# Optimization experiments

Measured on AMD Instinct MI355X. Metric: run time of the kernel, lower is better.

The kernel has to match this reference:

```python
import math
import jax, jax.numpy as jnp
from jax import lax
import numpy as np

D_MODEL = 1024
BATCH = 4
SEQ = 4096
DEPTH = 4

N_MIXERS = 2
N_NSA_LAYERS = (DEPTH + 1) // 2
N_DIFF_LAYERS = DEPTH // 2
HEAD_DIM = 64
ROPE_DIM = HEAD_DIM // 4
ROPE_THETA = 500000.0
NSA_HEADS = D_MODEL // HEAD_DIM
NSA_GROUPS = 4
NSA_HPG = NSA_HEADS // NSA_GROUPS
CMP_BLOCK = 32
CMP_STRIDE = 16
CMP_HIDDEN = 2 * HEAD_DIM
SEL_BLOCK = 64
SEL_TOPK = 16
WINDOW = 512
NSA_Q_CHUNK = 64
NSA_Q_W = NSA_HEADS * HEAD_DIM
NSA_KV_W = NSA_GROUPS * HEAD_DIM
NSA_IN = NSA_Q_W + 6 * NSA_KV_W + 3 * NSA_HEADS
DIFF_HEADS = D_MODEL // (2 * HEAD_DIM)
DIFF_V_DIM = 2 * HEAD_DIM
DIFF_W = DIFF_HEADS * 2 * HEAD_DIM
DIFF_IN = 3 * DIFF_W
ATT_BLOCK = 128
D_FF = 4 * D_MODEL
EPS = 1e-6
NEG_INF = -1e30
SEL_FORCE = 1e6


def rms_norm(x, g):
    xf = x.astype(jnp.float32)
    y = xf * lax.rsqrt(jnp.mean(xf * xf, axis=-1, keepdims=True) + EPS)
    return (y * g.astype(jnp.float32)).astype(x.dtype)


def rope_tables(positions):
    inv = ROPE_THETA ** (-jnp.arange(0, ROPE_DIM, 2, dtype=jnp.float32) / ROPE_DIM)
    ang = positions.astype(jnp.float32)[..., None] * inv
    return jnp.cos(ang), jnp.sin(ang)


def apply_partial_rope(x, cos, sin):
    half = ROPE_DIM // 2
    shape = cos.shape[:2] + (1,) * (x.ndim - 3) + cos.shape[-1:]
    c = cos.reshape(shape)
    s = sin.reshape(shape)
    x1 = x[..., :half].astype(jnp.float32)
    x2 = x[..., half:ROPE_DIM].astype(jnp.float32)
    rot = jnp.concatenate([x1 * c - x2 * s, x2 * c + x1 * s], axis=-1).astype(x.dtype)
    return jnp.concatenate([rot, x[..., ROPE_DIM:]], axis=-1)


def masked_softmax(s, mask):
    return jax.nn.softmax(jnp.where(mask, s, NEG_INF), axis=-1) * mask


def compress_blocks(blk, pe, w1, w2):
    B, NC = blk.shape[:2]
    z = (blk + pe[:, None, :]).transpose(0, 1, 3, 2, 4).reshape(B, NC, NSA_GROUPS, CMP_BLOCK * HEAD_DIM)
    return jax.nn.silu(z @ w1) @ w2


def nsa_mixer(h, cos, sin, w_in, b_gate, q_gain, k_gain, pe_k, w_ck1, w_ck2, pe_v, w_cv1, w_cv2, w_out):
    B, S, _ = h.shape
    G, HPG, dh = NSA_GROUPS, NSA_HPG, HEAD_DIM
    scale = 1.0 / math.sqrt(dh)
    sizes = [NSA_Q_W] + [NSA_KV_W] * 6 + [3 * NSA_HEADS]
    q, kc, vc, ks, vs, kw, vw, gl = jnp.split(h @ w_in, list(np.cumsum(sizes)[:-1]), axis=-1)
    q = rms_norm(q.reshape(B, S, NSA_HEADS, dh), q_gain)
    q_rot = apply_partial_rope(q, cos, sin)
    q_cmp = q.reshape(B, S, G, HPG, dh).transpose(0, 2, 3, 1, 4)
    q_rot = q_rot.reshape(B, S, G, HPG, dh).transpose(0, 2, 3, 1, 4)
    gates = jax.nn.sigmoid(gl.astype(jnp.float32) + b_gate.astype(jnp.float32)).reshape(B, S, NSA_HEADS, 3)

    n_cmp = (S - CMP_BLOCK) // CMP_STRIDE + 1
    idx = jnp.arange(n_cmp)[:, None] * CMP_STRIDE + jnp.arange(CMP_BLOCK)[None, :]
    kc = kc.reshape(B, S, G, dh)
    vc = vc.reshape(B, S, G, dh)
    k_cmp = rms_norm(compress_blocks(kc[:, idx], pe_k, w_ck1, w_ck2), k_gain[0]).transpose(0, 2, 1, 3)
    v_cmp = compress_blocks(vc[:, idx], pe_v, w_cv1, w_cv2).transpose(0, 2, 1, 3)
    cmp_start = jnp.arange(n_cmp) * CMP_STRIDE
    cmp_end = cmp_start + CMP_BLOCK - 1
    n_sel = S // SEL_BLOCK
    top_n = min(SEL_TOPK, n_sel)
    sel_start = jnp.arange(n_sel) * SEL_BLOCK
    overlap = ((cmp_start[:, None] <= sel_start[None, :] + SEL_BLOCK - 1)
               & (cmp_end[:, None] >= sel_start[None, :])).astype(jnp.float32)

    ks = apply_partial_rope(rms_norm(ks.reshape(B, S, G, dh), k_gain[1]), cos, sin)
    ks_blk = ks.transpose(0, 2, 1, 3).reshape(B, G, n_sel, SEL_BLOCK, dh)
    vs_blk = vs.reshape(B, S, G, dh).transpose(0, 2, 1, 3).reshape(B, G, n_sel, SEL_BLOCK, dh)
    kw = apply_partial_rope(rms_norm(kw.reshape(B, S, G, dh), k_gain[2]), cos, sin)
    pad = ((0, 0), (0, 0), (WINDOW, 0), (0, 0))
    kw_pad = jnp.pad(kw.transpose(0, 2, 1, 3), pad)
    vw_pad = jnp.pad(vw.reshape(B, S, G, dh).transpose(0, 2, 1, 3), pad)
    b_idx = jnp.arange(B)[:, None, None, None]
    g_idx = jnp.arange(G)[None, :, None, None]
    blk_ids = jnp.arange(n_sel)
    QC = NSA_Q_CHUNK

    def chunk(ci):
        s0 = ci * QC
        t = s0 + jnp.arange(QC)
        qc_ = lax.dynamic_slice_in_dim(q_cmp, s0, QC, axis=3)
        qr_ = lax.dynamic_slice_in_dim(q_rot, s0, QC, axis=3)
        sc = jnp.einsum('bghqd,bgcd->bghqc', qc_, k_cmp).astype(jnp.float32) * scale
        pc = masked_softmax(sc, cmp_end[None, :] <= t[:, None])
        o_cmp = jnp.einsum('bghqc,bgcd->bghqd', pc.astype(v_cmp.dtype), v_cmp)
        imp = jnp.einsum('bghqc,cs->bgqs', pc, overlap)
        bt = (t // SEL_BLOCK)[:, None]
        valid = blk_ids[None, :] <= bt
        forced = (blk_ids[None, :] == 0) | (blk_ids[None, :] == bt) | (blk_ids[None, :] == bt - 1)
        imp = jnp.where(forced, SEL_FORCE, jnp.where(valid, imp, -1.0))
        _, sel = lax.top_k(imp, top_n)
        kg = ks_blk[b_idx, g_idx, sel]
        vg = vs_blk[b_idx, g_idx, sel]
        ss = jnp.einsum('bghqd,bgqnld->bghqnl', qr_, kg).astype(jnp.float32) * scale
        tok = sel[..., None] * SEL_BLOCK + jnp.arange(SEL_BLOCK)
        ms = (tok <= t[:, None, None])[:, :, None]
        shp = ss.shape
        ps = masked_softmax(ss.reshape(shp[:4] + (top_n * SEL_BLOCK,)),
                            ms.reshape(ms.shape[:4] + (top_n * SEL_BLOCK,))).reshape(shp)
        o_sel = jnp.einsum('bghqnl,bgqnld->bghqd', ps.astype(vg.dtype), vg)
        kw_ = lax.dynamic_slice_in_dim(kw_pad, s0, WINDOW + QC, axis=2)
        vw_ = lax.dynamic_slice_in_dim(vw_pad, s0, WINDOW + QC, axis=2)
        kpos = s0 - WINDOW + jnp.arange(WINDOW + QC)
        mw = (kpos[None, :] <= t[:, None]) & (kpos[None, :] > t[:, None] - WINDOW) & (kpos[None, :] >= 0)
        sw = jnp.einsum('bghqd,bgkd->bghqk', qr_, kw_).astype(jnp.float32) * scale
        o_win = jnp.einsum('bghqk,bgkd->bghqd', masked_softmax(sw, mw).astype(vw_.dtype), vw_)
        g = lax.dynamic_slice_in_dim(gates, s0, QC, axis=1)
        g = g.reshape(B, QC, G, HPG, 3).transpose(0, 2, 3, 1, 4).astype(o_win.dtype)
        o = g[..., 0:1] * o_cmp + g[..., 1:2] * o_sel + g[..., 2:3] * o_win
        return o.transpose(0, 3, 1, 2, 4).reshape(B, QC, NSA_Q_W)

    outs = lax.map(chunk, jnp.arange(S // QC))
    return outs.transpose(1, 0, 2, 3).reshape(B, S, NSA_Q_W) @ w_out


def diff_mixer(h, cos, sin, layer_depth, w_in, q_gain, k_gain, lq1, lk1, lq2, lk2, subln_g, w_out):
    B, S, _ = h.shape
    dh = HEAD_DIM
    scale = 1.0 / math.sqrt(dh)
    q, k, v = jnp.split(h @ w_in, [DIFF_W, 2 * DIFF_W], axis=-1)
    q = apply_partial_rope(rms_norm(q.reshape(B, S, DIFF_HEADS, 2, dh), q_gain), cos, sin)
    k = apply_partial_rope(rms_norm(k.reshape(B, S, DIFF_HEADS, 2, dh), k_gain), cos, sin)
    q = q.transpose(0, 2, 3, 1, 4)
    k = k.transpose(0, 2, 3, 1, 4)
    v = v.reshape(B, S, DIFF_HEADS, DIFF_V_DIM).transpose(0, 2, 1, 3)
    lam_init = 0.8 - 0.6 * math.exp(-0.3 * (layer_depth - 1))
    lam = (jnp.exp(jnp.sum(lq1.astype(jnp.float32) * lk1.astype(jnp.float32)))
           - jnp.exp(jnp.sum(lq2.astype(jnp.float32) * lk2.astype(jnp.float32))) + lam_init)
    kpos = jnp.arange(S)

    def block(bi):
        s0 = bi * ATT_BLOCK
        qb = lax.dynamic_slice_in_dim(q, s0, ATT_BLOCK, axis=3)
        s = jnp.einsum('bhcqd,bhckd->bhcqk', qb, k).astype(jnp.float32) * scale
        t = s0 + jnp.arange(ATT_BLOCK)
        p = masked_softmax(s, kpos[None, :] <= t[:, None])
        a = p[:, :, 0] - lam * p[:, :, 1]
        o = jnp.einsum('bhqk,bhkd->bhqd', a.astype(v.dtype), v)
        o = rms_norm(o, subln_g) * (1.0 - lam_init)
        return o.transpose(0, 2, 1, 3).reshape(B, ATT_BLOCK, DIFF_W)

    outs = lax.map(block, jnp.arange(S // ATT_BLOCK))
    return outs.transpose(1, 0, 2, 3).reshape(B, S, DIFF_W) @ w_out


def setup_inputs(seed: int = 0) -> dict:
    key = jax.random.key(seed)
    ks = iter(jax.random.split(key, 32))
    D = D_MODEL

    def nrm(shape, scale):
        return jax.random.normal(next(ks), shape, jnp.float32) * scale

    def gain(shape):
        return 1.0 + nrm(shape, 0.02)

    x = nrm((BATCH, SEQ, D), 1.0)
    c = nrm((BATCH, D), 1.0)
    offsets = jax.random.randint(next(ks), (BATCH, 1), 0, 1024, dtype=jnp.int32)
    positions = (offsets + jnp.arange(SEQ, dtype=jnp.int32)[None, :]).astype(jnp.int32)
    NL, NDF = N_NSA_LAYERS, N_DIFF_LAYERS
    return {
        'x': x, 'c': c, 'positions': positions,
        'ln_mix_g': gain((DEPTH, D)), 'ln_mlp_g': gain((DEPTH, D)),
        'w_ada': nrm((DEPTH, D, 6 * D), D ** -0.5), 'b_ada': nrm((DEPTH, 6 * D), 0.01),
        'w_mlp_in': nrm((DEPTH, D, D_FF), D ** -0.5), 'w_mlp_out': nrm((DEPTH, D_FF, D), D_FF ** -0.5),
        'nsa_w_in': nrm((NL, D, NSA_IN), D ** -0.5), 'nsa_b_gate': nrm((NL, 3 * NSA_HEADS), 0.01),
        'nsa_q_gain': gain((NL, HEAD_DIM)), 'nsa_k_gain': gain((NL, 3, HEAD_DIM)),
        'nsa_pe_k': nrm((NL, CMP_BLOCK, HEAD_DIM), 0.1),
        'nsa_w_ck1': nrm((NL, CMP_BLOCK * HEAD_DIM, CMP_HIDDEN), (CMP_BLOCK * HEAD_DIM) ** -0.5),
        'nsa_w_ck2': nrm((NL, CMP_HIDDEN, HEAD_DIM), CMP_HIDDEN ** -0.5),
        'nsa_pe_v': nrm((NL, CMP_BLOCK, HEAD_DIM), 0.1),
        'nsa_w_cv1': nrm((NL, CMP_BLOCK * HEAD_DIM, CMP_HIDDEN), (CMP_BLOCK * HEAD_DIM) ** -0.5),
        'nsa_w_cv2': nrm((NL, CMP_HIDDEN, HEAD_DIM), CMP_HIDDEN ** -0.5),
        'nsa_w_out': nrm((NL, NSA_Q_W, D), NSA_Q_W ** -0.5),
        'diff_w_in': nrm((NDF, D, DIFF_IN), D ** -0.5),
        'diff_q_gain': gain((NDF, HEAD_DIM)), 'diff_k_gain': gain((NDF, HEAD_DIM)),
        'diff_lq1': nrm((NDF, HEAD_DIM), 0.1), 'diff_lk1': nrm((NDF, HEAD_DIM), 0.1),
        'diff_lq2': nrm((NDF, HEAD_DIM), 0.1), 'diff_lk2': nrm((NDF, HEAD_DIM), 0.1),
        'diff_subln_g': gain((NDF, DIFF_V_DIM)),
        'diff_w_out': nrm((NDF, DIFF_W, D), DIFF_W ** -0.5),
    }


def reference(x, c, positions, ln_mix_g, ln_mlp_g, w_ada, b_ada, w_mlp_in, w_mlp_out,
              nsa_w_in, nsa_b_gate, nsa_q_gain, nsa_k_gain, nsa_pe_k, nsa_w_ck1, nsa_w_ck2,
              nsa_pe_v, nsa_w_cv1, nsa_w_cv2, nsa_w_out,
              diff_w_in, diff_q_gain, diff_k_gain, diff_lq1, diff_lk1, diff_lq2, diff_lk2,
              diff_subln_g, diff_w_out):
# ... rest of the reference not shown
```

## Files before the change

kernel.hip:

```cpp
#include <hip/hip_runtime.h>
#include <hip/hip_cooperative_groups.h>
#include <hip/hip_bf16.h>
#include <cstdio>
#include <cstdint>
#include <cstring>
#include <utility>
namespace cg = cooperative_groups;

typedef unsigned short bf16_t;
typedef unsigned long long u64;

constexpr int D = 1024, NB = 4, S = 4096, T = NB * S, DFF = 4096;
constexpr int NSA_IN = 2608, NSA_P = 2816, DIFF_IN = 3072;
constexpr float EPS = 1e-6f;
constexpr float C2 = 0.125f * 1.4426950408889634f;
constexpr int NTHR = 512;
constexpr int LDS_BYTES = 147456;
constexpr unsigned long long REPEAT_MASK = 0ull;
constexpr int REPEAT_SUB = 0;

constexpr size_t MiB = 1u << 20;
constexpr size_t WS_CTL = 0, CTL_ZERO_BYTES = 1 * MiB;
constexpr int CW_BAR = 4096;
constexpr int MISC_OFF = LDS_BYTES - 64;
// ... 331 lines not shown
  const bf16*Qw=Qh+(rowbase+q0+wid*QBLK)*ldq;
  const bf16*Kh=Kh0+(rowbase+(long)t_lo*KVBLK)*ldkv,*Vh=Vh0+(rowbase+(long)t_lo*KVBLK)*ldkv;
  const unsigned lds0=(unsigned)(uintptr_t)shm;
  float*wsf=(float*)(shm+LDS_WS)+wid*64;
  const bf16*ksrc=Kh+(long)lane*ldkv+wid*8;
  const bf16*vsrc=Vh+(long)(16*(wid&3)+(lane>>2))*ldkv+(wid>>2)*32+(lane&3)*8;
  const unsigned kdst=lds0+LDS_K+wid*1024, vdst=lds0+LDS_V+wid*1024;
  #define DMA_K(t,slot) glds16(ksrc+(long)(t)*KVBLK*ldkv,(unsigned)__builtin_amdgcn_readfirstlane(kdst+(slot)))
  #define DMA_V(t,slot) glds16(vsrc+(long)(t)*KVBLK*ldkv,(unsigned)__builtin_amdgcn_readfirstlane(vdst+(slot)))
  const int vb0=(int)(lds0+LDS_V)+((lane>>4)&1)*32+(lane&3)*8+(4*hi+((lane&15)>>2))*64;
  const char*Kbase=shm+LDS_K; bf16x8 kf[8];
  const lds_cptr shm3=(lds_cptr)shm; const lds_cptr kp0=shm3+LDS_K+hi*1024+r32*16; const lds_cptr vp0=shm3+LDS_V+((lane>>4)&1)*32+(lane&3)*8+(4*hi+((lane&15)>>2))*64;
  const int NT=(q0+QB)/KVBLK-t_lo;
  DMA_K(0,0);DMA_V(0,0);DMA_K(1,SLOTB);
  bf16x8 qr[4];
  #pragma unroll
  for(int d0=0;d0<4;++d0)qr[d0]=*reinterpret_cast<const bf16x8*>(&Qw[(long)r32*ldq+d0*16+hi*8]);
  float mhat=0.f,l_reg=0.f;f32x16 o[2];o[0]=f32x16{};o[1]=f32x16{};f32x16 negm=f32x16{};asm volatile("":"+v"(negm));
  const int qrel=wid*QBLK+r32;
  unsigned long long msk=0ull; if(MODE==1) msk=selrow[q0+qrel];
  #define XMASK(P0,P1,t) do{ if(MODE==1) smask(P0,P1,((msk>>(t))&1ull)!=0ull); if(MODE==2){ if(lower&&(t)<4) lmask(P0,P1,(t),qrel,hi); } }while(0)
  #define CMASK(P0,P1,t) do{ XMASK(P0,P1,t); int jb_=(t)-(NT-4); if(jb_>=0)cmask(P0,P1,jb_,qrel,hi);}while(0)
  bool resc=false;
  #define START(P0,P1) do{ const float rm=rowmax(P0,P1); resc=false; \
    { const float dl=rm; mhat=fadd_s(mhat,dl); \
      _Pragma("unroll") for(int r=0;r<16;++r){P0[r]=fsub_s(P0[r],dl);P1[r]=fsub_s(P1[r],dl);} \
      _Pragma("unroll") for(int r=0;r<16;++r)negm[r]=-mhat; asm volatile("":"+v"(negm)); } \
    _Pragma("unroll") for(int r=0;r<16;++r)P0[r]=__builtin_amdgcn_exp2f(P0[r]); }while(0)
  #define RESC() do{ if(resc){ asm volatile("s_waitcnt lgkmcnt(0)":::"memory"); \
      _Pragma("unroll") for(int d_=0;d_<2;++d_) _Pragma("unroll") for(int r=0;r<16;++r)o[d_][r]*=wsf[crow(r,hi)]; } }while(0)
  f32x16 pA0,pA1,pB0,pB1;
  int sl_prev=0,sl_cur=0,sl_next=SLOTB;
  #define ROT() do{sl_prev=sl_cur;sl_cur=sl_next;sl_next=(sl_next==(NSLOT-1)*SLOTB)?0:sl_next+SLOTB;}while(0)
  DMA_K(2,2*SLOTB);
  WAIT_BAR(3);
  qkt(pA0,pA1,Kbase,qr,negm,r32,hi);asm volatile("s_nop 15\n\ts_nop 7":"+v"(pA0),"+v"(pA1));CMASK(pA0,pA1,0);
  START(pA0,pA1);
  _Pragma("unroll") for(int r=0;r<16;++r)pA1[r]=__builtin_amdgcn_exp2f(pA1[r]);
  WAIT_BAR(0);
  DMA_K(3,0);DMA_V(1,SLOTB);
  ROT();
  kload8(kf,kp0+sl_cur);
  WAIT_BAR(2);
  s16x4 vlo[8],vhi[8]; u32x4 pw0,pw1,pw2,pw3;
  #define PKW(P,B) cvtpk_s(P[B],P[B+1])
  #define PAF(k) __builtin_bit_cast(bf16x8,pw##k)
  #define VFR(i) (bf16x8){vlo[i][0],vlo[i][1],vlo[i][2],vlo[i][3],vhi[i][0],vhi[i][1],vhi[i][2],vhi[i][3]}
  #define PIN(x) asm volatile("":"+v"(x))
  #define MX3(a,b,c) __builtin_fmaxf(__builtin_fmaxf((a),(b)),(c))
  #define GAPA(MF,A0,A1,A2,A3,W0,W1,PW) do{ MF; sacc+=A0; sacc+=A1; sacc+=A2; sacc+=A3; PIN(sacc); W0; W1; PIN(PW); SBAR(); }while(0)
  #define EX(v) __builtin_amdgcn_exp2f(v)
  #define GAPB(MF,X,B) do{ MF; X[B]=EX(X[B]); X[B+1]=EX(X[B+1]); X[B+2]=EX(X[B+2]); X[B+3]=EX(X[B+3]); PIN(X); SBAR(); }while(0)
  #define VRD(i) do{ vlo[i]=vtr(vp_+(((i)>>2)*4096+((i)&3)*1024)); vhi[i]=vtr(vp_+(((i)>>2)*4096+((i)&3)*1024+512)); }while(0)
  #define KRD(G,j) do{ if(G){ kload2(kf,kp0+sl_next,j); SBAR(); } }while(0)
  #define STEP(C0,C1,P0,P1,t,GK,GV,GL) do{ SBAR(); \
    const lds_cptr vp_=vp0+sl_prev; \
    VRD(0); SBAR(); float sacc=(P0[0]+P0[1]); \
    GAPA(C0=__builtin_amdgcn_mfma_f32_32x32x16_bf16(kf[0],qr[0],negm,0,0,0), P0[2],P0[3],P0[4],P0[5],     pw0[0]=PKW(P0,0), pw0[1]=PKW(P0,2), pw0); \
    VRD(4); SBAR(); GAPA(C1=__builtin_amdgcn_mfma_f32_32x32x16_bf16(kf[1],qr[0],negm,0,0,0), P0[6],P0[7],P0[8],P0[9],     pw0[2]=PKW(P0,4), pw0[3]=PKW(P0,6), pw0); \
    VRD(1); SBAR(); GAPA(C0=__builtin_amdgcn_mfma_f32_32x32x16_bf16(kf[2],qr[1],C0,0,0,0),   P0[10],P0[11],P0[12],P0[13], pw1[0]=PKW(P0,8), pw1[1]=PKW(P0,10), pw1); \
    VRD(5); SBAR(); GAPA(C1=__builtin_amdgcn_mfma_f32_32x32x16_bf16(kf[3],qr[1],C1,0,0,0),   P0[14],P0[15],P1[0],P1[1],   pw1[2]=PKW(P0,12),pw1[3]=PKW(P0,14), pw1); \
    VRD(2); SBAR(); GAPA(C0=__builtin_amdgcn_mfma_f32_32x32x16_bf16(kf[4],qr[2],C0,0,0,0),   P1[2],P1[3],P1[4],P1[5],     pw2[0]=PKW(P1,0), pw2[1]=PKW(P1,2), pw2); \
    VRD(6); SBAR(); GAPA(C1=__builtin_amdgcn_mfma_f32_32x32x16_bf16(kf[5],qr[2],C1,0,0,0),   P1[6],P1[7],P1[8],P1[9],     pw2[2]=PKW(P1,4), pw2[3]=PKW(P1,6), pw2); \
    VRD(3); SBAR(); GAPA(C0=__builtin_amdgcn_mfma_f32_32x32x16_bf16(kf[6],qr[3],C0,0,0,0),   P1[10],P1[11],P1[12],P1[13], pw3[0]=PKW(P1,8), pw3[1]=PKW(P1,10), pw3); \
    VRD(7); SBAR(); GAPA(C1=__builtin_amdgcn_mfma_f32_32x32x16_bf16(kf[7],qr[3],C1,0,0,0),   P1[14],P1[15],0.f,0.f,       pw3[2]=PKW(P1,12),pw3[3]=PKW(P1,14), pw3); \
    l_reg+=sacc; \
    if(GK){DMA_K((t)+3,sl_cur);} if(GV){DMA_V((t)+1,sl_next);} \
    CMASK(C0,C1,t); \
    { float a=MX3(C0[0],C0[1],C1[0]),b=MX3(C0[2],C0[3],C1[1]); a=MX3(a,C1[2],C1[3]); \
      _Pragma("unroll") for(int r=4;r<16;r+=4){a=MX3(a,C0[r],C0[r+1]);b=MX3(b,C0[r+2],C0[r+3]);a=MX3(a,C1[r],C1[r+1]);b=MX3(b,C1[r+2],C1[r+3]);} \
      float rm=__builtin_fmaxf(a,b); { auto rr=__builtin_amdgcn_permlane32_swap(__float_as_uint(rm),__float_as_uint(rm),false,false); rm=__builtin_fmaxf(__uint_as_float(rr[0]),__uint_as_float(rr[1])); } \
      resc=false; \
      if(__builtin_expect(__any(rm>(float)THRL),0)){ const float dl=__builtin_fmaxf(rm,0.f); mhat+=dl; \
        _Pragma("unroll") for(int r=0;r<16;++r){C0[r]-=dl;C1[r]-=dl;} \
        _Pragma("unroll") for(int r=0;r<16;++r)negm[r]=-mhat; asm volatile("":"+v"(negm)); \
        const float f=__builtin_amdgcn_exp2f(-dl); l_reg*=f; if(hi==0)wsf[r32]=f; resc=true; } } \
    SBAR(); \
    GAPB(o[0]=__builtin_amdgcn_mfma_f32_32x32x16_bf16(PAF(0),VFR(0),o[0],0,0,0), C0,0); \
    GAPB(o[1]=__builtin_amdgcn_mfma_f32_32x32x16_bf16(PAF(0),VFR(4),o[1],0,0,0), C0,4); \
    KRD(GL,0); GAPB(o[0]=__builtin_amdgcn_mfma_f32_32x32x16_bf16(PAF(1),VFR(1),o[0],0,0,0), C0,8); \
    KRD(GL,1); GAPB(o[1]=__builtin_amdgcn_mfma_f32_32x32x16_bf16(PAF(1),VFR(5),o[1],0,0,0), C0,12); \
    KRD(GL,2); GAPB(o[0]=__builtin_amdgcn_mfma_f32_32x32x16_bf16(PAF(2),VFR(2),o[0],0,0,0), C1,0); \
    KRD(GL,3); GAPB(o[1]=__builtin_amdgcn_mfma_f32_32x32x16_bf16(PAF(2),VFR(6),o[1],0,0,0), C1,4); \
    GAPB(o[0]=__builtin_amdgcn_mfma_f32_32x32x16_bf16(PAF(3),VFR(3),o[0],0,0,0), C1,8); \
    GAPB(o[1]=__builtin_amdgcn_mfma_f32_32x32x16_bf16(PAF(3),VFR(7),o[1],0,0,0), C1,12); \
    }while(0)
  int t=1;
  #undef CMASK
  #define CMASK(P0,P1,t) XMASK(P0,P1,t)
  for(;t+5<NT;t+=2){
    STEP(pB0,pB1,pA0,pA1,t,true,true,true);     WAIT_BAR(2); RESC(); ROT();
    STEP(pA0,pA1,pB0,pB1,t+1,true,true,true);   WAIT_BAR(2); RESC(); ROT();
  }
  #undef CMASK
  #define CMASK(P0,P1,t) do{ XMASK(P0,P1,t); int jb_=(t)-(NT-4); if(jb_>=0)cmask(P0,P1,jb_,qrel,hi);}while(0)
  #define ENDW(tt) do{ if((tt)+3<NT){WAIT_BAR(2);} else if((tt)+2<NT){WAIT_BAR(1);} else {WAIT_BAR(0);} }while(0)
  for(;t+1<NT;t+=2){
    STEP(pB0,pB1,pA0,pA1,t,(t+3<NT),(t+1<NT),(t+1<NT));       ENDW(t);   RESC(); ROT();
    STEP(pA0,pA1,pB0,pB1,t+1,(t+4<NT),(t+2<NT),(t+2<NT));     ENDW(t+1); RESC(); ROT();
  }
  STEP(pB0,pB1,pA0,pA1,NT-1,false,false,false); RESC();
  { float sacc=pB0[0]+pB0[1]; _Pragma("unroll") for(int r=2;r<16;++r)sacc+=pB0[r]; _Pragma("unroll") for(int r=0;r<16;++r)sacc+=pB1[r]; l_reg+=sacc;
    pw0=(u32x4){PKW(pB0,0),PKW(pB0,2),PKW(pB0,4),PKW(pB0,6)};pw1=(u32x4){PKW(pB0,8),PKW(pB0,10),PKW(pB0,12),PKW(pB0,14)};pw2=(u32x4){PKW(pB1,0),PKW(pB1,2),PKW(pB1,4),PKW(pB1,6)};pw3=(u32x4){PKW(pB1,8),PKW(pB1,10),PKW(pB1,12),PKW(pB1,14)};
    SBAR(); pv(o,vb0+sl_cur,PAF(0),PAF(1),PAF(2),PAF(3)); }
  #undef PKW
  #undef PAF
  #undef VFR
  #undef PIN
  #undef MX3
  #undef GAPA
  #undef GAPB
  #undef EX
  #undef VRD
  #undef KRD
  #undef STEP
  #undef ENDW
  {auto rr=__builtin_amdgcn_permlane32_swap(__float_as_uint(l_reg),__float_as_uint(l_reg),false,false);l_reg=__uint_as_float(rr[0])+__uint_as_float(rr[1]);}
  if(hi==0)wsf[32+r32]=l_reg;asm volatile("s_waitcnt lgkmcnt(0)":::"memory");
  float rli[16];
  #pragma unroll
  for(int r=0;r<16;++r)rli[r]=__builtin_amdgcn_rcpf(wsf[32+crow(r,hi)]);
  bf16*Ow=Oh+(rowbase+q0+wid*QBLK)*ldo;
  { bf16*stg=(bf16*)(shm+LDS_OST)+wid*2048;
    #pragma unroll
    for(int r=0;r<16;++r){const int orow=crow(r,hi);
      #pragma unroll
      for(int d0=0;d0<2;++d0)stg[orow*64+d0*32+r32]=__float2bfloat16(o[d0][r]*rli[r]);}
    asm volatile("s_waitcnt lgkmcnt(0)":::"memory");
    #pragma unroll
    for(int i=0;i<4;++i){const int row=i*8+(lane>>3),ch=lane&7; u32x4 v=*(const u32x4*)(stg+row*64+ch*8);
      if(MODE==1){ const long grow=rowbase+q0+wid*QBLK+row;
        const unsigned short*ocmp=(const unsigned short*)(P(ws)+WS_ATT)+mix.hd*64, *owin=(const unsigned short*)(P(ws)+WS_ATT+64*MiB)+mix.hd*64;
        const u32x4 a=*(const u32x4*)(ocmp+grow*ldo+ch*8), c=*(const u32x4*)(owin+grow*ldo+ch*8);
        const unsigned short*gp=(const unsigned short*)(P(ws)+WS_PROJ)+grow*NSA_P+2560+mix.hd*3; const float*bgp=P(nsa_b_gate)+mix.j*48+mix.hd*3;
        const float g0=1.0f/(1.0f+__expf(-(__uint_as_float((unsigned)gp[0]<<16)+bgp[0]))), g1=1.0f/(1.0f+__expf(-(__uint_as_float((unsigned)gp[1]<<16)+bgp[1]))), g2=1.0f/(1.0f+__expf(-(__uint_as_float((unsigned)gp[2]<<16)+bgp[2])));
        #pragma unroll
        for(int e=0;e<4;++e){ const float alo=__uint_as_float(a[e]<<16),ahi=__uint_as_float(a[e]&0xffff0000u), vlo=__uint_as_float(v[e]<<16),vhi=__uint_as_float(v[e]&0xffff0000u), clo=__uint_as_float(c[e]<<16),chi=__uint_as_float(c[e]&0xffff0000u);
          v[e]=cvtpk_s(g0*alo+g1*vlo+g2*clo, g0*ahi+g1*vhi+g2*chi); } }
      ATTN_STORE16(Ow+(long)row*ldo+ch*8,v);} }
  asm volatile("s_waitcnt lgkmcnt(0)\n\ts_barrier":::"memory");
  #undef DMA_K
  #undef DMA_V
  #undef CMASK
  #undef XMASK
  #undef START
  #undef RESC
  #undef ROT
}
constexpr int ATTN_LDS_BYTES=LDS_BYTES;
#undef SBAR
#undef WAIT_BAR
}

__device__ __forceinline__ void ph_attn_diff_fast(unsigned char* lds) {
  using namespace attn_body;
  const bf16* PROJ = (const bf16*)(P(ws) + WS_PROJ); bf16* ATT = (bf16*)(P(ws) + WS_ATT);
  const int G = gdim_(), bx = bid_(); const int v0 = (G % 8 == 0) ? (bx % 8) * (G / 8) + bx / 8 : bx;
  for (int vcu = v0; vcu < 256; vcu += G) {
    const int bhp = vcu >> 1, half = bhp & 1, c = (bhp >> 1) & 1, h8 = (bhp >> 2) & 7, b = bhp >> 5;
#pragma unroll 1
    for (int i = 0; i < 8; ++i) { const int sp = 4 * (vcu & 1) + (i >> 1); const int qb = (i & 1) ? 15 - sp : sp;
      attn_unit<8, 0>((long)b * S, qb, PROJ + (h8 * 2 + c) * 64, DIFF_IN, PROJ + 1024 + (h8 * 2 + c) * 64, PROJ + 2048 + h8 * 128 + half * 64, DIFF_IN,
                      ATT + c * 1024 + h8 * 128 + half * 64, 2048, nullptr, (char*)lds, NsaMix{}); }
  }
}
__device__ __forceinline__ void ph_attn_sel_fast(int j, unsigned char* lds) {
  using namespace attn_body;
  const bf16* PROJ = (const bf16*)(P(ws) + WS_PROJ); bf16* OC = (bf16*)(P(ws) + WS_OC);
  const u64* SEL = (const u64*)(P(ws) + WS_SEL);
  const int G = gdim_(), bx = bid_(); const int v0 = (G % 8 == 0) ? (bx % 8) * (G / 8) + bx / 8 : bx;
  for (int vcu = v0; vcu < 256; vcu += G) {
    const int bh = vcu >> 2, hd = bh & 15, b = bh >> 4, g = hd >> 2;
    const NsaMix mix{hd, j};
#pragma unroll 1
    for (int i = 0; i < 4; ++i) { const int sp = 2 * (vcu & 3) + (i >> 1); const int qb = (i & 1) ? 15 - sp : sp;
      attn_unit<8, 1>((long)b * S, qb, PROJ + hd * 64, NSA_P, PROJ + 1536 + g * 64, PROJ + 1792 + g * 64, NSA_P, OC + hd * 64, 1024, SEL + (size_t)(b * 4 + g) * S, (char*)lds, mix); }
  }
}
__device__ __forceinline__ void ph_attn_win_fast(unsigned char* lds) {
  using namespace attn_body;
  const bf16* PROJ = (const bf16*)(P(ws) + WS_PROJ); bf16* OWIN = (bf16*)(P(ws) + WS_ATT + 64 * MiB);
  const int G = gdim_(), bx = bid_(); const int v0 = (G % 8 == 0) ? (bx % 8) * (G / 8) + bx / 8 : bx;
  for (int vcu = v0; vcu < 256; vcu += G) {
    const int bh = vcu >> 2, hd = bh & 15, b = bh >> 4, g = hd >> 2;
#pragma unroll 1
    for (int i = 0; i < 4; ++i) { const int qb = (vcu & 3) + 4 * i;
      attn_unit<8, 2>((long)b * S, qb, PROJ + hd * 64, NSA_P, PROJ + 2048 + g * 64, PROJ + 2304 + g * 64, NSA_P, OWIN + hd * 64, 1024, nullptr, (char*)lds, NsaMix{}); }
  }
}

#define XB_TMO      128
#define XB_XCNT(j)  (256  + 64 * (j))
#define XB_XSUB(j)  (1280 + 64 * (j))
#define XB_XGEN(j)  (2304 + 64 * (j))
#define XB_TOP      3328
#define XB_TOPGEN   3392
#define XCD_BAR_WORDS 3456
#define XB_SPIN_CAP (1u << 18)

__device__ __forceinline__ unsigned xb_ld(unsigned* p)              { return __hip_atomic_load(p, __ATOMIC_RELAXED, __HIP_MEMORY_SCOPE_AGENT); }
__device__ __forceinline__ unsigned xb_add(unsigned* p, unsigned v) { return __hip_atomic_fetch_add(p, v, __ATOMIC_RELAXED, __HIP_MEMORY_SCOPE_AGENT); }
__device__ __forceinline__ unsigned xb_xcc_id() { return (unsigned)__builtin_amdgcn_s_getreg((3 << 11) | 20) & 0xFu; }
#define XB_SPIN(cond, bar) do { unsigned _sp = 0; while (cond) { __builtin_amdgcn_s_sleep(1); \
    if ((++_sp & 255u) == 0u) { if (xb_ld(&(bar)[XB_TMO])) break; if (_sp > XB_SPIN_CAP) { atomicAdd(&(bar)[XB_TMO], 1u); break; } } } } while (0)

struct XcdBarrier {
    unsigned* bar; unsigned x;
    volatile __attribute__((address_space(3))) unsigned* st;
};

__device__ __forceinline__ XcdBarrier xcd_barrier_post(unsigned* bar, volatile __attribute__((address_space(3))) unsigned* st) {
    XcdBarrier b; b.bar = bar; b.x = xb_xcc_id(); b.st = st;
    if (tid_() == 0) (void)xb_add(&bar[XB_XCNT(b.x)], 1u);
    return b;
}
__device__ __forceinline__ void xcd_barrier_complete(unsigned* bar, unsigned x, unsigned& nloc, unsigned& nx) {
    const unsigned G = gridDim.x * gridDim.y * gridDim.z;
    unsigned sum, cnt, mine, sp = 0u;
    for (;;) {
        sum = 0u; cnt = 0u; mine = 0u;
#pragma unroll
        for (unsigned j = 0; j < 16; ++j) { const unsigned c = xb_ld(&bar[XB_XCNT(j)]); sum += c; cnt += (c > 0u) ? 1u : 0u; mine = (j == x) ? c : mine; }
        if (sum == G) break;
        __builtin_amdgcn_s_sleep(1);
        if ((++sp & 255u) == 0u) { if (xb_ld(&bar[XB_TMO])) break; if (sp > XB_SPIN_CAP) { atomicAdd(&bar[XB_TMO], 1u); break; } }
    }
    nloc = mine > 0u ? mine : 1u; nx = cnt > 0u ? cnt : 1u;
}

__device__ __forceinline__ void xcd_barrier(const XcdBarrier& b) {
    asm volatile("s_waitcnt vmcnt(0)" ::: "memory");
    __syncthreads();
    if (tid_() == 0) {
        unsigned* bar = b.bar;
        __builtin_amdgcn_s_waitcnt(0);
        unsigned nloc = b.st[0], nx = b.st[1];
        if (nloc == 0u) { xcd_barrier_complete(bar, b.x, nloc, nx); b.st[0] = nloc; b.st[1] = nx; }
        const unsigned old = xb_add(&bar[XB_XSUB(b.x)], 1u);
        const unsigned gen = old / nloc;
        if (old + 1u == (gen + 1u) * nloc) {
            __builtin_amdgcn_fence(__ATOMIC_RELEASE, "agent");
            asm volatile("s_waitcnt vmcnt(0)" ::: "memory");
            const unsigned og = xb_add(&bar[XB_TOP], 1u);
            const unsigned tg = og / nx;
            if (og + 1u == (tg + 1u) * nx) xb_add(&bar[XB_TOPGEN], 1u);
            else XB_SPIN(xb_ld(&bar[XB_TOPGEN]) == tg, bar);
            __builtin_amdgcn_fence(__ATOMIC_ACQUIRE, "agent");
            xb_add(&bar[XB_XGEN(b.x)], 1u);
            asm volatile("s_waitcnt vmcnt(0)" ::: "memory");
        } else {
            XB_SPIN(xb_ld(&bar[XB_XGEN(b.x)]) == gen, bar);
            __builtin_amdgcn_fence(__ATOMIC_ACQUIRE, "agent");
            asm volatile("s_waitcnt vmcnt(0)" ::: "memory");
        }
    }
    __syncthreads();
}

__device__ __forceinline__ void ph_prologue(unsigned char* lds) {
  const int tid = tid_();
  float* silu = (float*)lds;
  float* red = silu + 4096;
  float* MOD = (float*)(P(ws) + WS_MOD);
  for (int i = tid; i < 4096; i += NTHR) { const float v = P(c)[i]; silu[i] = v / (1.f + expf(-v)); }
  __syncthreads();
  const int cc = tid & 31, ks = tid >> 5;
  for (int item = bid_(); item < 768 + 16; item += gdim_()) {
    if (item < 768) {
      const int l = item / 192, nc = item % 192;
      const float* w = P(w_ada) + ((size_t)l * 1024 + ks * 64) * 6144 + nc * 32 + cc;
      float wv[64];
#pragma unroll
      for (int k = 0; k < 64; ++k) wv[k] = w[(size_t)k * 6144];
      float a0 = 0.f, a1 = 0.f, a2 = 0.f, a3 = 0.f;
#pragma unroll
      for (int k = 0; k < 64; ++k) { const int kk = ks * 64 + k; a0 += silu[kk] * wv[k]; a1 += silu[1024 + kk] * wv[k]; a2 += silu[2048 + kk] * wv[k]; a3 += silu[3072 + kk] * wv[k]; }
      red[(ks * 4 + 0) * 32 + cc] = a0; red[(ks * 4 + 1) * 32 + cc] = a1; red[(ks * 4 + 2) * 32 + cc] = a2; red[(ks * 4 + 3) * 32 + cc] = a3;
      __syncthreads();
      if (tid < 128) { const int bb = tid >> 5; float sacc = 0.f;
#pragma unroll
        for (int q = 0; q < 16; ++q) sacc += red[(q * 4 + bb) * 32 + cc];
        MOD[(size_t)(l * 4 + bb) * 6144 + nc * 32 + cc] = sacc + P(b_ada)[l * 6144 + nc * 32 + cc]; }
      __syncthreads();
    } else {
      const int it = item - 768, jk = it >> 2, nc = it & 3, jj = jk >> 1, kv = jk & 1;
      const float* pe = (kv ? P(nsa_pe_v) : P(nsa_pe_k)) + jj * 2048 + ks * 128; const float* w1 = (kv ? P(nsa_w_cv1) : P(nsa_w_ck1)) + ((size_t)jj * 2048 + ks * 128) * 128 + nc * 32 + cc;
      float a = 0.f;
#pragma unroll 2
      for (int k0 = 0; k0 < 128; k0 += 64) { float wv[64];
#pragma unroll
        for (int k = 0; k < 64; ++k) wv[k] = w1[(size_t)(k0 + k) * 128];
#pragma unroll
        for (int k = 0; k < 64; ++k) a += pe[k0 + k] * wv[k]; }
      red[ks * 32 + cc] = a;
      __syncthreads();
      if (tid < 32) { float sacc = 0.f;
#pragma unroll
        for (int q = 0; q < 16; ++q) sacc += red[q * 32 + cc];
        ((float*)(P(ws) + WS_SMALL))[64 + jk * 128 + nc * 32 + cc] = sacc; }
      __syncthreads();
    }
  }
  float* rope = (float*)(P(ws) + WS_ROPE);
  for (int m = bid_() * NTHR + tid; m < T; m += gdim_() * NTHR) {
    const float fp = (float)P(pos)[m];
    const float INV[8] = {1.0f, 0.1939227432012558f, 0.03760603070259094f, 0.007292664609849453f, 0.0014142135623842478f, 0.00027424818836152554f, 5.3182957344688475e-05f, 1.0313385246263351e-05f};
#pragma unroll
    for (int i = 0; i < 8; ++i) {
      const float ang = fp * INV[i];
      const double a = (double)ang; const double kq = rint(a * 0.63661977236758134308); const double r = a - kq * 1.57079632679489661923;
      const int q = (int)((long long)kq & 3ll);
      const double r2 = r * r;
      const double sr = r * (1.0 + r2 * (-1.0 / 6 + r2 * (1.0 / 120 + r2 * (-1.0 / 5040 + r2 * (1.0 / 362880 + r2 * (-1.0 / 39916800 + r2 * (1.0 / 6227020800.0)))))));
      const double cr = 1.0 + r2 * (-0.5 + r2 * (1.0 / 24 + r2 * (-1.0 / 720 + r2 * (1.0 / 40320 + r2 * (-1.0 / 3628800 + r2 * (1.0 / 479001600.0))))));
      const double sn = (q == 0) ? sr : (q == 1) ? cr : (q == 2) ? -sr : -cr;
      const double cs = (q == 0) ? cr : (q == 1) ? -sr : (q == 2) ? -cr : sr;
// ... 355 lines not shown
    __syncthreads();
    float* imw = IMP + wave * 8 * 65;
    bf16_t* stg = (bf16_t*)(lds + 83968) + wave * 2048;
#pragma unroll 1
    for (int ui = 0; ui < 4; ++ui) {
      const int qc = (vcu & 15) + 16 * ui, t0 = qc * 64, tq0 = t0 + 8 * wave;
      const int t = tq0 + q8;
      for (int i = lane; i < 8 * 65; i += 64) imw[i] = 0.f;
      bf16x8_t qr[4];
      { const bf16_t* qp = QC + ((size_t)b * S + t) * D + (g * 4 + hh) * 64 + hi * 8;
#pragma unroll
        for (int d0 = 0; d0 < 4; ++d0) qr[d0] = *(const bf16x8_t*)(qp + d0 * 16); }
      const int nc = (tq0 + 7 >= 31) ? (((tq0 + 7 - 31) >> 4) + 1) : 0; const int nct = (nc + 31) >> 5;
      int climit = (t - 31) >> 4; if (climit > 254) climit = 254;
      const int cfull = (tq0 - 31) >> 4;
#define CMP_TILE(PACC, ct) do { \
        _Pragma("unroll") for (int q = 0; q < 16; ++q) PACC[q] = 0.f; \
        _Pragma("unroll") for (int d0 = 0; d0 < 4; ++d0) { const bf16x8_t kf = *(const bf16x8_t*)(Kimg + (2 * d0 + hi) * 4096 + (32 * (ct) + r32) * 16); PACC = __builtin_amdgcn_mfma_f32_32x32x16_bf16(kf, qr[d0], PACC, 0, 0, 0); } \
        if (32 * (ct) + 31 > cfull) { const int rel = climit - 32 * (ct) - 4 * hi; \
          _Pragma("unroll") for (int q = 0; q < 16; ++q) PACC[q] = (((q & 3) + 8 * (q >> 2)) <= rel) ? PACC[q] : -INFINITY; } } while (0)
      float mx = -INFINITY, sum = 0.f;
#pragma unroll 1
      for (int ct = 0; ct < nct; ++ct) { f32x16_t pacc; CMP_TILE(pacc, ct);
        float tm = pacc[0];
#pragma unroll
        for (int q = 1; q < 16; ++q) tm = fmaxf(tm, pacc[q]);
        const float mn = fmaxf(mx, tm), mns = (mn == -INFINITY) ? 0.f : mn;
        float ts = 0.f;
#pragma unroll
        for (int q = 0; q < 16; ++q) ts += __builtin_amdgcn_exp2f(pacc[q] - mns);
        sum = sum * __builtin_amdgcn_exp2f(mx - mns) + ts; mx = mn; }
      { const float mo = __shfl_xor(mx, 32), so = __shfl_xor(sum, 32); const float M = fmaxf(mx, mo), Ms = (M == -INFINITY) ? 0.f : M;
        sum = sum * __builtin_amdgcn_exp2f(mx - Ms) + so * __builtin_amdgcn_exp2f(mo - Ms); mx = Ms; }
      const float ms = mx;
      const float inv = sum > 0.f ? 1.0f / sum : 0.f;
      f32x16_t o0, o1;
#pragma unroll
      for (int q = 0; q < 16; ++q) { o0[q] = 0.f; o1[q] = 0.f; }
      float carry = 0.f;
#pragma unroll 1
      for (int ct = 0; ct < nct; ++ct) {
        f32x16_t pr; CMP_TILE(pr, ct);
#pragma unroll
        for (int q = 0; q < 16; ++q) pr[q] = __builtin_amdgcn_exp2f(pr[q] - ms) * inv;
        float qs[4], recv[4];
#pragma unroll
        for (int g4 = 0; g4 < 4; ++g4) { float a = (pr[4 * g4] + pr[4 * g4 + 1]) + (pr[4 * g4 + 2] + pr[4 * g4 + 3]), l3 = pr[4 * g4 + 3];
          a += __shfl_xor(a, 8); l3 += __shfl_xor(l3, 8); a += __shfl_xor(a, 16); l3 += __shfl_xor(l3, 16);
          qs[g4] = a; recv[g4] = __shfl_xor(l3, 32); }
        if (hh == 0) {
#pragma unroll
          for (int g4 = 0; g4 < 4; ++g4) { const float nb = hi ? recv[g4] : (g4 ? recv[g4 - 1] : carry); imw[q8 * 65 + 8 * ct + 2 * g4 + hi] = qs[g4] + nb; } }
        carry = recv[3];
#pragma unroll
        for (int s2 = 0; s2 < 2; ++s2) {
          uint4 pw; pw.x = pg8::cvt_pk_bf16(pr[8 * s2 + 0], pr[8 * s2 + 1]); pw.y = pg8::cvt_pk_bf16(pr[8 * s2 + 2], pr[8 * s2 + 3]);
          pw.z = pg8::cvt_pk_bf16(pr[8 * s2 + 4], pr[8 * s2 + 5]); pw.w = pg8::cvt_pk_bf16(pr[8 * s2 + 6], pr[8 * s2 + 7]);
          const bf16x8_t pa = __builtin_bit_cast(bf16x8_t, pw);
          const int cb = (32 * ct + 16 * s2 + 4 * hi) * 2;
          { const uint2 lo = *(const uint2*)(VTl + r32 * 520 + cb), hi2 = *(const uint2*)(VTl + r32 * 520 + cb + 16);
            uint4 vv; vv.x = lo.x; vv.y = lo.y; vv.z = hi2.x; vv.w = hi2.y; o0 = __builtin_amdgcn_mfma_f32_32x32x16_bf16(pa, __builtin_bit_cast(bf16x8_t, vv), o0, 0, 0, 0); }
          { const uint2 lo = *(const uint2*)(VTl + (32 + r32) * 520 + cb), hi2 = *(const uint2*)(VTl + (32 + r32) * 520 + cb + 16);
            uint4 vv; vv.x = lo.x; vv.y = lo.y; vv.z = hi2.x; vv.w = hi2.y; o1 = __builtin_amdgcn_mfma_f32_32x32x16_bf16(pa, __builtin_bit_cast(bf16x8_t, vv), o1, 0, 0, 0); }
        }
      }
#undef CMP_TILE
      if (hh == 0 && hi == 0 && nct > 0 && nct < 8) imw[q8 * 65 + 8 * nct] = carry;
      {
#pragma unroll
        for (int q = 0; q < 16; ++q) { const int row = (q & 3) + 8 * (q >> 2) + 4 * hi; stg[row * 64 + r32] = (bf16_t)f2bf(o0[q]); stg[row * 64 + 32 + r32] = (bf16_t)f2bf(o1[q]); }
        asm volatile("s_waitcnt lgkmcnt(0)" ::: "memory");
#pragma unroll
        for (int i = 0; i < 4; ++i) { const int row = i * 8 + (lane >> 3), ch = lane & 7;
          *(uint4*)(OCMP + ((size_t)b * S + tq0 + (row & 7)) * D + (g * 4 + (row >> 3)) * 64 + ch * 8) = *(const uint4*)(stg + row * 64 + ch * 8); }
      }
      asm volatile("s_waitcnt lgkmcnt(0)" ::: "memory");
#pragma unroll 1
      for (int k8 = 0; k8 < 8; ++k8) {
        const int tq = tq0 + k8, bt = tq >> 6, sb = lane;
        const float v = imw[k8 * 65 + sb];
        const bool forced = (sb == 0) || (sb == bt) || (sb == bt - 1), valid = sb <= bt;
        const float vv = forced ? (1e6f + (float)(64 - sb)) : (valid ? v : (-1.0f - (float)sb));
        const unsigned bits = __float_as_uint(vv); const unsigned key = (bits & 0x80000000u) ? ~bits : (bits | 0x80000000u);
        unsigned prefix = 0u;
#pragma unroll 1
        for (int bit = 31; bit >= 0; --bit) { const unsigned cand = prefix | (1u << bit); const int cnt = __popcll(__ballot(key >= cand)); if (cnt >= 16) prefix = cand; }
        const u64 gt = __ballot(key > prefix); u64 eq = __ballot(key == prefix);
        int need = 16 - __popcll(gt); u64 m = gt;
        while (need > 0 && eq != 0ull) { const u64 low = eq & (0ull - eq); m |= low; eq ^= low; --need; }
        if (lane == 0) SEL[(size_t)bg * S + tq] = m;
      }
      asm volatile("s_waitcnt lgkmcnt(0)" ::: "memory");
    }
  }
}

__device__ __forceinline__ void ph_combine_nsa(int j) {
  const bf16_t* PROJ = (const bf16_t*)(P(ws) + WS_PROJ);
  const bf16_t* OCMP = (const bf16_t*)(P(ws) + WS_ATT); const bf16_t* OSEL = OCMP + (size_t)T * D; const bf16_t* OWIN = OSEL + (size_t)T * D;
  bf16_t* OC = (bf16_t*)(P(ws) + WS_OC);
  for (size_t i = (size_t)bid_() * NTHR + tid_(); i < (size_t)T * 128; i += (size_t)gdim_() * NTHR) {
    const size_t m = i >> 7; const int cg8 = (int)(i & 127), hd = cg8 >> 3;
    float gt[3];
#pragma unroll
    for (int r = 0; r < 3; ++r) { const float gl = bf2f(PROJ[m * NSA_P + 2560 + hd * 3 + r]) + P(nsa_b_gate)[j * 48 + hd * 3 + r]; gt[r] = 1.0f / (1.0f + expf(-gl)); }
    float a[8], bb[8], cc[8], o[8];
    unpack8(*(const uint4*)(OCMP + m * D + cg8 * 8), a); unpack8(*(const uint4*)(OSEL + m * D + cg8 * 8), bb); unpack8(*(const uint4*)(OWIN + m * D + cg8 * 8), cc);
#pragma unroll
    for (int k = 0; k < 8; ++k) o[k] = gt[0] * a[k] + gt[1] * bb[k] + gt[2] * cc[k];
    *(uint4*)(OC + m * D + cg8 * 8) = pack8(o);
  }
}
__device__ __forceinline__ void ph_combine_diff(int j) {
  const bf16_t* ATT = (const bf16_t*)(P(ws) + WS_ATT); bf16_t* OC = (bf16_t*)(P(ws) + WS_OC);
  const float lam = ((const float*)(P(ws) + WS_SMALL))[j]; const float osc = 1.0f - lam_init_of(j);
  const int tid = tid_(), lane = tid & 63, wave = tid >> 6;
  for (int m = bid_() * 8 + wave; m < T; m += gdim_() * 8) {
#pragma unroll
    for (int it = 0; it < 2; ++it) {
      const int col = it * 512 + lane * 8;
      float a[8], b2[8], o[8]; unpack8(*(const uint4*)(ATT + (size_t)m * 2048 + col), a); unpack8(*(const uint4*)(ATT + (size_t)m * 2048 + 1024 + col), b2);
      float ss = 0.f;
#pragma unroll
      for (int k = 0; k < 8; ++k) { o[k] = a[k] - lam * b2[k]; ss += o[k] * o[k]; }
      ss += __shfl_xor(ss, 1); ss += __shfl_xor(ss, 2); ss += __shfl_xor(ss, 4); ss += __shfl_xor(ss, 8);
      const float rstd = 1.0f / sqrtf(ss * (1.0f / 128.0f) + EPS);
#pragma unroll
      for (int k = 0; k < 8; ++k) o[k] = o[k] * rstd * P(diff_subln_g)[j * 128 + (col & 127) + k] * osc;
      *(uint4*)(OC + (size_t)m * D + col) = pack8(o);
    }
  }
}

constexpr int N_PHASES = 1 + 4 * 10;
template <int PH> __device__ __forceinline__ bool phase_body(unsigned char* lds) {
  bool did = true;
  if constexpr (PH == 0) { ph_prologue(lds); __syncthreads(); ph_weights(lds); }
  else {
    constexpr int i = (PH - 1) / 10, lp = (PH - 1) % 10, j = i >> 1; constexpr bool nsa = (i & 1) == 0;
    float* MOD = (float*)(P(ws) + WS_MOD);
    bf16_t* H = (bf16_t*)(P(ws) + WS_H); bf16_t* PROJ = (bf16_t*)(P(ws) + WS_PROJ); bf16_t* OC = (bf16_t*)(P(ws) + WS_OC); bf16_t* HID = (bf16_t*)(P(ws) + WS_HID);
    const float* mod = MOD + (size_t)i * 4 * 6144;
    const float* xcur = (i == 0 && lp < 7) ? P(x) : P(out);
    if constexpr (lp == 0) ph_norm(xcur, P(ln_mix_g) + i * D, mod, 0, 1024, H);
    const bf16_t* WTL = (const bf16_t*)(P(ws) + WS_WT + (size_t)i * WT_LAYER);
    PG8_LAS unsigned char* l3 = (PG8_LAS unsigned char*)lds;
    if constexpr (lp == 1) {
      constexpr int N = nsa ? NSA_P : DIFF_IN;
      pg8::Gemm g{H, WTL, T, N, D}; pg8::StaticOrder S; S.init(T, N, gdim_(), bid_());
      pg8::EpiBf16<0> E{PROJ, N};
      pg8::gemm_phase<pg8::EpiBf16<0>, pg8::StaticOrder, true, true>(l3, g, S, E);
    }
    if constexpr (lp == 2) { if constexpr (nsa) { ph_post_nsa(j, PROJ, OC); ph_compress(j, lds); } else ph_post_diff(j, PROJ); }
    if constexpr (lp == 3) { if constexpr (nsa) { ph_cmp_attn(lds); if (REPEAT_SUB == 1) { __syncthreads(); ph_cmp_attn(lds); } __syncthreads(); ph_attn_win_fast(lds); if (REPEAT_SUB == 2) ph_attn_win_fast(lds); } else ph_attn_diff_fast(lds); }
    if constexpr (lp == 4) { if constexpr (nsa) ph_attn_sel_fast(j, lds); else did = false; }
    if constexpr (lp == 5) { if constexpr (nsa) did = false; else ph_combine_diff(j); }
    if constexpr (lp == 6) {
      pg8::Gemm g{OC, WTL + WT_OUT / 2, T, D, D}; pg8::StaticOrder S; S.init(T, D, gdim_(), bid_());
      pg8::EpiResid E{xcur, P(out), mod + 2048};
      pg8::gemm_phase<pg8::EpiResid, pg8::StaticOrder, true, true>(l3, g, S, E);
    }
    if constexpr (lp == 7) ph_norm(P(out), P(ln_mlp_g) + i * D, mod, 3072, 4096, H);
    if constexpr (lp == 8) {
      pg8::Gemm g{H, WTL + WT_MI / 2, T, DFF, D}; pg8::StaticOrder S; S.init(T, DFF, gdim_(), bid_());
      pg8::EpiBf16<2> E{HID, DFF};
      pg8::gemm_phase<pg8::EpiBf16<2>, pg8::StaticOrder, true, true>(l3, g, S, E);
    }
    if constexpr (lp == 9) {
      pg8::Gemm g{HID, WTL + WT_MO / 2, T, D, DFF}; pg8::StaticOrder S; S.init(T, D, gdim_(), bid_());
      pg8::EpiResid E{P(out), P(out), mod + 5120};
      pg8::gemm_phase<pg8::EpiResid, pg8::StaticOrder, true, true>(l3, g, S, E);
    }
  }
  return did;
}
template <int PH> __device__ __forceinline__ void run_phase(unsigned char* lds, int lo, int hi, const XcdBarrier& bar) {
  if (PH < lo || PH >= hi) return;
  const bool did = phase_body<PH>(lds);
  if constexpr (((REPEAT_MASK >> PH) & 1ull) != 0ull) { if (did) { if (PH == 0) cg::this_grid().sync(); else xcd_barrier(bar); phase_body<PH>(lds); } }
  if (did && PH + 1 < hi) { if (PH == 0) cg::this_grid().sync(); else xcd_barrier(bar); }
}
template <int... I> __device__ __forceinline__ void run_all(std::integer_sequence<int, I...>, unsigned char* lds, int lo, int hi, const XcdBarrier& bar) { (run_phase<I>(lds, lo, hi, bar), ...); }
__global__ void __launch_bounds__(NTHR) fwd_kernel(Params p) {
  extern __shared__ __attribute__((aligned(16))) unsigned char lds[];
  volatile __attribute__((address_space(3))) unsigned* misc = (volatile __attribute__((address_space(3))) unsigned*)((__attribute__((address_space(3))) unsigned char*)lds + MISC_OFF);
  if (tid_() < 16) misc[tid_()] = 0u;
  __syncthreads();
  const XcdBarrier bar = xcd_barrier_post((unsigned*)(P(ws) + WS_CTL) + CW_BAR, misc);
  run_all(std::make_integer_sequence<int, N_PHASES>{}, lds, p.ph_lo, p.ph_hi, bar);
}

extern "C" void kernel_launch(void* const* d_in, const int* in_sizes, int n_in, void* d_out, int out_size, void* d_ws, size_t ws_size, hipStream_t stream) {
  static int grid = 0;
  if (grid == 0) {
    if (n_in != 29 || out_size != T * D || ws_size < WS_END) { fprintf(stderr, "kernel_launch: unexpected problem (n_in %d, out %d, ws %zu)\n", n_in, out_size, ws_size); grid = -1; return; }
    int dev = 0, cus = 0, per_cu = 0;
    hipGetDevice(&dev); hipDeviceGetAttribute(&cus, hipDeviceAttributeMultiprocessorCount, dev);
    hipFuncSetAttribute((const void*)fwd_kernel, hipFuncAttributeMaxDynamicSharedMemorySize, LDS_BYTES);
    hipOccupancyMaxActiveBlocksPerMultiprocessor(&per_cu, (const void*)fwd_kernel, NTHR, LDS_BYTES);
    if (per_cu < 1) { fprintf(stderr, "kernel_launch: occupancy query says %d blocks/CU\n", per_cu); per_cu = 1; }
    grid = cus * 1;
    (void)hipGetLastError();
  }
  if (grid < 0) return;
  if (hipMemsetAsync((char*)d_ws + WS_CTL, 0, CTL_ZERO_BYTES, stream) != hipSuccess) { fprintf(stderr, "kernel_launch: memset failed\n"); return; }
  Params p{};
  memcpy((void*)&p, (const void*)d_in, 29 * sizeof(void*));
  p.out = (float*)d_out; p.ws = (unsigned char*)d_ws; p.ph_lo = 0; p.ph_hi = N_PHASES;
  void* args[] = {&p};
  hipError_t e = hipLaunchCooperativeKernel((const void*)fwd_kernel, dim3(grid), dim3(NTHR), args, LDS_BYTES, stream);
  if (e != hipSuccess) fprintf(stderr, "cooperative launch failed: %s (grid %d)\n", hipGetErrorString(e), grid);
}
```

Before: 3.821 ms.

## Fuse differential-attention combine and subln into the attention phase per head tile

Result: no change. 3.813 ms (-0.2%).

```diff
diff --git a/kernel.hip b/kernel.hip
--- a/kernel.hip
+++ b/kernel.hip
@@ -507,16 +507,38 @@
 #undef WAIT_BAR
 }
 
-__device__ __forceinline__ void ph_attn_diff_fast(unsigned char* lds) {
+__device__ __forceinline__ void ph_attn_diff_fast(int j, unsigned char* lds) {
   using namespace attn_body;
+  typedef unsigned u32x4_t __attribute__((ext_vector_type(4)));
   const bf16* PROJ = (const bf16*)(P(ws) + WS_PROJ); bf16* ATT = (bf16*)(P(ws) + WS_ATT);
   const int G = gdim_(), bx = bid_(); const int v0 = (G % 8 == 0) ? (bx % 8) * (G / 8) + bx / 8 : bx;
   for (int vcu = v0; vcu < 256; vcu += G) {
-    const int bhp = vcu >> 1, half = bhp & 1, c = (bhp >> 1) & 1, h8 = (bhp >> 2) & 7, b = bhp >> 5;
+    const int bh8 = vcu >> 3, h8 = bh8 & 7, b = bh8 >> 3, sp = vcu & 7;
 #pragma unroll 1
-    for (int i = 0; i < 8; ++i) { const int sp = 4 * (vcu & 1) + (i >> 1); const int qb = (i & 1) ? 15 - sp : sp;
-      attn_unit<8, 0>((long)b * S, qb, PROJ + (h8 * 2 + c) * 64, DIFF_IN, PROJ + 1024 + (h8 * 2 + c) * 64, PROJ + 2048 + h8 * 128 + half * 64, DIFF_IN,
-                      ATT + c * 1024 + h8 * 128 + half * 64, 2048, nullptr, (char*)lds, NsaMix{}); }
+    for (int pi = 0; pi < 2; ++pi) { const int qb = pi ? sp : 15 - sp;
+#pragma unroll 1
+      for (int u4 = 0; u4 < 4; ++u4) { const int c = u4 >> 1, half = u4 & 1;
+        attn_unit<8, 0>((long)b * S, qb, PROJ + (h8 * 2 + c) * 64, DIFF_IN, PROJ + 1024 + (h8 * 2 + c) * 64, PROJ + 2048 + h8 * 128 + half * 64, DIFF_IN,
+                        ATT + c * 1024 + h8 * 128 + half * 64, 2048, nullptr, (char*)lds, NsaMix{}); }
+      asm volatile("s_waitcnt vmcnt(0)" ::: "memory"); __syncthreads();
+      { const int tid = tid_(), lane = tid & 63, wave = tid >> 6;
+        const float lam = ((const float*)(P(ws) + WS_SMALL))[j]; const float osc = 1.0f - lam_init_of(j);
+        const unsigned short* A = (const unsigned short*)ATT; bf16_t* OC = (bf16_t*)(P(ws) + WS_OC); const float* sg = P(diff_subln_g) + j * 128 + (lane & 15) * 8;
+#pragma unroll 2
+        for (int it = 0; it < 8; ++it) { const size_t m = (size_t)b * S + qb * 256 + it * 32 + wave * 4 + (lane >> 4); const int col = h8 * 128 + (lane & 15) * 8;
+          const u32x4_t av = __builtin_nontemporal_load((const u32x4_t*)(A + m * 2048 + col)), bv = __builtin_nontemporal_load((const u32x4_t*)(A + m * 2048 + 1024 + col));
+          float o[8]; float ss = 0.f;
+#pragma unroll
+          for (int e = 0; e < 4; ++e) { o[2 * e] = __uint_as_float(av[e] << 16) - lam * __uint_as_float(bv[e] << 16); o[2 * e + 1] = __uint_as_float(av[e] & 0xffff0000u) - lam * __uint_as_float(bv[e] & 0xffff0000u); }
+#pragma unroll
+          for (int k = 0; k < 8; ++k) ss += o[k] * o[k];
+          ss += __shfl_xor(ss, 1); ss += __shfl_xor(ss, 2); ss += __shfl_xor(ss, 4); ss += __shfl_xor(ss, 8);
+          const float rstd = 1.0f / sqrtf(ss * (1.0f / 128.0f) + EPS);
+#pragma unroll
+          for (int k = 0; k < 8; ++k) o[k] = o[k] * rstd * sg[k] * osc;
+          *(uint4*)(OC + m * 1024 + col) = pack8(o); }
+      }
+    }
   }
 }
 __device__ __forceinline__ void ph_attn_sel_fast(int j, unsigned char* lds) {
@@ -1178,9 +1200,9 @@
       pg8::gemm_phase<pg8::EpiBf16<0>, pg8::StaticOrder, true, true>(l3, g, S, E);
     }
     if constexpr (lp == 2) { if constexpr (nsa) { ph_post_nsa(j, PROJ, OC); ph_compress(j, lds); } else ph_post_diff(j, PROJ); }
-    if constexpr (lp == 3) { if constexpr (nsa) { ph_cmp_attn(lds); if (REPEAT_SUB == 1) { __syncthreads(); ph_cmp_attn(lds); } __syncthreads(); ph_attn_win_fast(lds); if (REPEAT_SUB == 2) ph_attn_win_fast(lds); } else ph_attn_diff_fast(lds); }
+    if constexpr (lp == 3) { if constexpr (nsa) { ph_cmp_attn(lds); if (REPEAT_SUB == 1) { __syncthreads(); ph_cmp_attn(lds); } __syncthreads(); ph_attn_win_fast(lds); if (REPEAT_SUB == 2) ph_attn_win_fast(lds); } else ph_attn_diff_fast(j, lds); }
     if constexpr (lp == 4) { if constexpr (nsa) ph_attn_sel_fast(j, lds); else did = false; }
-    if constexpr (lp == 5) { if constexpr (nsa) did = false; else ph_combine_diff(j); }
+    if constexpr (lp == 5) did = false;
     if constexpr (lp == 6) {
       pg8::Gemm g{OC, WTL + WT_OUT / 2, T, D, D}; pg8::StaticOrder S; S.init(T, D, gdim_(), bid_());
       pg8::EpiResid E{xcur, P(out), mod + 2048};
```
